# Kernel optimization log

Hardware: AMD Instinct MI355X
Metric: run time of the kernel (lower is better)

## Reference

```python
"""Bidirectional hybrid encoder trunk: DEPTH layers of parallel head groups.

Each layer (sandwich RMSNorm around both sub-layers):
  h   = RMSNorm_pre(x)
  p   = h @ W_in   (one combined projection, columns partitioned among head groups)
  A: order-2 bidirectional Hyena on 256 channels (width-3 centred short conv, implicit
     FFN filters x exponential-decay window, FFT long convolutions, two gates)
  B: GQA, 8 query heads / 2 kv heads of 64, per-head q/k RMSNorm, 2-D axial rotary
  C: MLA, 4 heads, q rank 256, kv rank 128, nope 64 + decoupled shared rotary key 32, v 64
  y   = concat(RMSNorm(A), RMSNorm(B), RMSNorm(C)) @ W_out
  x  += RMSNorm_post(y)
  x  += RMSNorm_post(ConvGLU(RMSNorm_pre(x)))   gelu(dwconv3(h W_g)) * dwconv3(h W_u) -> W_down
Input x: (BATCH, SEQ, D_MODEL) float32. Output: (BATCH, SEQ, D_MODEL).
"""
import math
import jax, jax.numpy as jnp
from jax import lax
import numpy as np

D_MODEL = 1024
BATCH = 2
SEQ = 8192
DEPTH = 2

GRID_W = 64
Q_BLOCK = 128
NORM_EPS = 1e-6
ROPE_THETA = 10000.0

HY_D = 256
HY_ORDER = 2
HY_EMB = 33
HY_BANDS = (HY_EMB - 1) // 2
HY_FILTER_HIDDEN = 64
HY_DECAY_TARGET = 1e-2
HY_FAST_DECAY_PCT = 0.3
HY_SLOW_DECAY_PCT = 1.5

GQA_HEADS = 8
GQA_KV_HEADS = 2
GQA_HEAD_DIM = 64

MLA_HEADS = 4
MLA_Q_RANK = 256
MLA_KV_RANK = 128
MLA_NOPE_DIM = 64
MLA_ROPE_DIM = 32
MLA_V_DIM = 64

D_MIX = HY_D + GQA_HEADS * GQA_HEAD_DIM + MLA_HEADS * MLA_V_DIM

D_FF = 2816

IN_SPLITS = ((HY_ORDER + 1) * HY_D, GQA_HEADS * GQA_HEAD_DIM, GQA_KV_HEADS * GQA_HEAD_DIM,
             GQA_KV_HEADS * GQA_HEAD_DIM, MLA_Q_RANK, MLA_KV_RANK, MLA_ROPE_DIM)
D_IN = 1952


F32 = jnp.float32


def rms_norm(x, g):
    xf = x.astype(F32)
    y = xf * lax.rsqrt(jnp.mean(xf * xf, axis=-1, keepdims=True) + NORM_EPS)
    return (y * g.astype(F32)).astype(x.dtype)


def dwconv3(x, w, b):
    xp = jnp.pad(x, ((0, 0), (1, 1), (0, 0)))
    return xp[:, :-2] * w[0] + xp[:, 1:-1] * w[1] + xp[:, 2:] * w[2] + b


def axial_rope_tables(row_idx, col_idx, rot_dim):
    n_axis = rot_dim // 4
    inv = ROPE_THETA ** (-jnp.arange(n_axis, dtype=F32) / n_axis)
    ang = jnp.concatenate([row_idx[:, None].astype(F32) * inv,
                           col_idx[:, None].astype(F32) * inv], axis=-1)
    return jnp.cos(ang), jnp.sin(ang)


def apply_rope(x, cos, sin):
    x1, x2 = jnp.split(x.astype(F32), 2, axis=-1)
    return jnp.concatenate([x1 * cos - x2 * sin, x1 * sin + x2 * cos], axis=-1).astype(x.dtype)


def hyena_position_features(L):
    t = jnp.linspace(0.0, 1.0, L, dtype=F32)[:, None]
    w = 2.0 * math.pi * jnp.arange(L, dtype=F32)[:, None] / L
    f = jnp.linspace(1e-4, HY_BANDS - 1, HY_BANDS, dtype=F32)[None, :]
    z = jnp.concatenate([t, jnp.cos(f * w), -jnp.sin(f * w)], axis=-1)
    max_decay = math.log(HY_DECAY_TARGET) / HY_FAST_DECAY_PCT
    min_decay = math.log(HY_DECAY_TARGET) / HY_SLOW_DECAY_PCT
    deltas = jnp.linspace(min_decay, max_decay, HY_D, dtype=F32)
    window = jnp.exp(-t * jnp.abs(deltas)[None, :])
    return z, window


def hyena_filters(z, window, w1, b1, f1, w2, b2, f2, w3):
    h = jnp.sin(f1.astype(F32) * (z @ w1.astype(F32) + b1.astype(F32)))
    h = jnp.sin(f2.astype(F32) * (h @ w2.astype(F32) + b2.astype(F32)))
    h = (h @ w3.astype(F32)).reshape(-1, HY_ORDER, 2, HY_D)
    return h * window[:, None, None, :]


def bidir_fftconv(u, h_fwd, h_bwd, skip):
    L = u.shape[1]
    k = jnp.concatenate([h_fwd, h_bwd[::-1]], axis=0)
    uf = jnp.fft.rfft(u.astype(F32), n=2 * L, axis=1)
    kf = jnp.fft.rfft(k, axis=0)
    y = jnp.fft.irfft(uf * kf[None], n=2 * L, axis=1)[:, :L]
    return (y + u.astype(F32) * skip.astype(F32)).astype(u.dtype)


def hyena_mixer(u, conv_w, conv_b, filters, skip):
    uc = dwconv3(u, conv_w, conv_b)
    v, x1, x2 = jnp.split(uc, 3, axis=-1)
    z = v
    for i, gate in enumerate((x1, x2)):
        z = gate * bidir_fftconv(z, filters[:, i, 0], filters[:, i, 1], skip[i])
    return z


def gqa_attention(q, k, v, scale):
    B, L, Hq, d = q.shape
    Hkv = k.shape[2]
    G = Hq // Hkv
    nb = L // Q_BLOCK
    qb = q.reshape(B, nb, Q_BLOCK, Hkv, G, d).transpose(1, 0, 3, 4, 2, 5)

    def one_block(qi):
        s = jnp.einsum('bkgqd,bskd->bkgqs', qi, k, preferred_element_type=F32) * scale
        p = jax.nn.softmax(s, axis=-1).astype(v.dtype)
        return jnp.einsum('bkgqs,bskd->bkgqd', p, v)

    o = lax.map(one_block, qb)
    return o.transpose(1, 0, 4, 2, 3, 5).reshape(B, L, Hq * d)


def mla_attention(q_nope, q_pe, k_nope, k_pe, v, scale):
    B, L, H, dn = q_nope.shape
    dr = q_pe.shape[-1]
    dv = v.shape[-1]
    nb = L // Q_BLOCK
    qn = q_nope.reshape(B, nb, Q_BLOCK, H, dn).transpose(1, 0, 3, 2, 4)
    qr = q_pe.reshape(B, nb, Q_BLOCK, H, dr).transpose(1, 0, 3, 2, 4)

    def one_block(args):
        qn_i, qr_i = args
        s = (jnp.einsum('bhqd,bshd->bhqs', qn_i, k_nope, preferred_element_type=F32)
             + jnp.einsum('bhqr,bsr->bhqs', qr_i, k_pe, preferred_element_type=F32)) * scale
        p = jax.nn.softmax(s, axis=-1).astype(v.dtype)
        return jnp.einsum('bhqs,bshd->bhqd', p, v)

    o = lax.map(one_block, (qn, qr))
    return o.transpose(1, 0, 3, 2, 4).reshape(B, L, H * dv)


def setup_inputs(seed: int = 0) -> dict:
    key = jax.random.key(seed)
    ks = jax.random.split(key, 30)

    def nrm(k, shape, scale):
        return jax.random.normal(k, shape, F32) * scale

    def gain(k, n):
        return 1.0 + 0.05 * jax.random.normal(k, (DEPTH, n), F32)

    hy_cols = (HY_ORDER + 1) * HY_D
    return {
        'x': nrm(ks[0], (BATCH, SEQ, D_MODEL), 1.0),
        'mix_pre_norm': gain(ks[1], D_MODEL),
        'w_in': nrm(ks[2], (DEPTH, D_MODEL, D_IN), D_MODEL ** -0.5),
        'hy_conv_w': nrm(ks[3], (DEPTH, 3, hy_cols), 3 ** -0.5),
        'hy_conv_b': nrm(ks[4], (DEPTH, hy_cols), 0.01),
        'hy_filt_w1': nrm(ks[5], (DEPTH, HY_EMB, HY_FILTER_HIDDEN), HY_EMB ** -0.5),
        'hy_filt_b1': nrm(ks[6], (DEPTH, HY_FILTER_HIDDEN), 0.1),
        'hy_filt_freq1': gain(ks[7], HY_FILTER_HIDDEN),
        'hy_filt_w2': nrm(ks[8], (DEPTH, HY_FILTER_HIDDEN, HY_FILTER_HIDDEN), HY_FILTER_HIDDEN ** -0.5),
        'hy_filt_b2': nrm(ks[9], (DEPTH, HY_FILTER_HIDDEN), 0.1),
        'hy_filt_freq2': gain(ks[10], HY_FILTER_HIDDEN),
        'hy_filt_w3': nrm(ks[11], (DEPTH, HY_FILTER_HIDDEN, HY_ORDER * 2 * HY_D), HY_FILTER_HIDDEN ** -0.5),
        'hy_skip': nrm(ks[12], (DEPTH, HY_ORDER, HY_D), 0.5),
        'gqa_q_norm': gain(ks[13], GQA_HEAD_DIM),
        'gqa_k_norm': gain(ks[14], GQA_HEAD_DIM),
        'mla_q_a_norm': gain(ks[15], MLA_Q_RANK),
        'mla_w_uq': nrm(ks[16], (DEPTH, MLA_Q_RANK, MLA_HEADS * (MLA_NOPE_DIM + MLA_ROPE_DIM)), MLA_Q_RANK ** -0.5),
        'mla_kv_a_norm': gain(ks[17], MLA_KV_RANK),
        'mla_w_ukv': nrm(ks[18], (DEPTH, MLA_KV_RANK, MLA_HEADS * (MLA_NOPE_DIM + MLA_V_DIM)), MLA_KV_RANK ** -0.5),
        'hy_out_norm': gain(ks[19], HY_D),
        'gqa_out_norm': gain(ks[20], GQA_HEADS * GQA_HEAD_DIM),
        'mla_out_norm': gain(ks[21], MLA_HEADS * MLA_V_DIM),
        'w_out': nrm(ks[22], (DEPTH, D_MIX, D_MODEL), D_MIX ** -0.5),
        'mix_post_norm': gain(ks[23], D_MODEL),
        'ffn_pre_norm': gain(ks[24], D_MODEL),
        'w_up': nrm(ks[25], (DEPTH, D_MODEL, 2 * D_FF), D_MODEL ** -0.5),
        'ffn_conv_w': nrm(ks[26], (DEPTH, 3, 2 * D_FF), 3 ** -0.5),
        'ffn_conv_b': nrm(ks[27], (DEPTH, 2 * D_FF), 0.01),
        'w_down': nrm(ks[28], (DEPTH, D_FF, D_MODEL), D_FF ** -0.5),
        'ffn_post_norm': gain(ks[29], D_MODEL),
    }


def reference(x, mix_pre_norm, w_in, hy_conv_w, hy_conv_b, hy_filt_w1, hy_filt_b1, hy_filt_freq1,
              hy_filt_w2, hy_filt_b2, hy_filt_freq2, hy_filt_w3, hy_skip, gqa_q_norm, gqa_k_norm,
              mla_q_a_norm, mla_w_uq, mla_kv_a_norm, mla_w_ukv, hy_out_norm, gqa_out_norm,
              mla_out_norm, w_out, mix_post_norm, ffn_pre_norm, w_up, ffn_conv_w, ffn_conv_b,
              w_down, ffn_post_norm):
    B, L, _ = x.shape
    rows = L // GRID_W
    row_idx = jnp.broadcast_to(jnp.arange(rows)[:, None], (rows, GRID_W)).reshape(L)
    col_idx = jnp.broadcast_to(jnp.arange(GRID_W)[None, :], (rows, GRID_W)).reshape(L)

    cos_g, sin_g = axial_rope_tables(row_idx, col_idx, GQA_HEAD_DIM)
    cos_m, sin_m = axial_rope_tables(row_idx, col_idx, MLA_ROPE_DIM)
    z_pos, window = hyena_position_features(L)
    offsets = [int(o) for o in np.cumsum(IN_SPLITS)[:-1]]

    for l in range(DEPTH):
        h = rms_norm(x, mix_pre_norm[l])
        proj = h @ w_in[l]
        hy_in, gq, gk, gv, mq, mkv, mkr = jnp.split(proj, offsets, axis=-1)

        filters = hyena_filters(z_pos, window, hy_filt_w1[l], hy_filt_b1[l], hy_filt_freq1[l],
                                hy_filt_w2[l], hy_filt_b2[l], hy_filt_freq2[l], hy_filt_w3[l])
        y_hy = hyena_mixer(hy_in, hy_conv_w[l], hy_conv_b[l], filters, hy_skip[l])

        q = rms_norm(gq.reshape(B, L, GQA_HEADS, GQA_HEAD_DIM), gqa_q_norm[l])
        k = rms_norm(gk.reshape(B, L, GQA_KV_HEADS, GQA_HEAD_DIM), gqa_k_norm[l])
        q = apply_rope(q, cos_g[:, None, :], sin_g[:, None, :])
        k = apply_rope(k, cos_g[:, None, :], sin_g[:, None, :])
        v = gv.reshape(B, L, GQA_KV_HEADS, GQA_HEAD_DIM)
        y_gqa = gqa_attention(q, k, v, GQA_HEAD_DIM ** -0.5)

        cq = rms_norm(mq, mla_q_a_norm[l])
        qm = (cq @ mla_w_uq[l]).reshape(B, L, MLA_HEADS, MLA_NOPE_DIM + MLA_ROPE_DIM)
        q_nope, q_pe = jnp.split(qm, [MLA_NOPE_DIM], axis=-1)
        q_pe = apply_rope(q_pe, cos_m[:, None, :], sin_m[:, None, :])
        ckv = rms_norm(mkv, mla_kv_a_norm[l])
        kv = (ckv @ mla_w_ukv[l]).reshape(B, L, MLA_HEADS, MLA_NOPE_DIM + MLA_V_DIM)
        k_nope, v_m = jnp.split(kv, [MLA_NOPE_DIM], axis=-1)
        k_pe = apply_rope(mkr, cos_m, sin_m)
        y_mla = mla_attention(q_nope, q_pe, k_nope, k_pe, v_m,
                              (MLA_NOPE_DIM + MLA_ROPE_DIM) ** -0.5)

        groups = jnp.concatenate([rms_norm(y_hy, hy_out_norm[l]),
                                  rms_norm(y_gqa, gqa_out_norm[l]),
                                  rms_norm(y_mla, mla_out_norm[l])], axis=-1)
        x = x + rms_norm(groups @ w_out[l], mix_post_norm[l])

        h = rms_norm(x, ffn_pre_norm[l])
        up = dwconv3(h @ w_up[l], ffn_conv_w[l], ffn_conv_b[l])
        gate, val = jnp.split(up, 2, axis=-1)
        f = (jax.nn.gelu(gate, approximate=True) * val) @ w_down[l]
        x = x + rms_norm(f, ffn_post_norm[l])
    return x
```

## Files before the change

kernel.hip:

```cpp
#include <hip/hip_runtime.h>
#include <hip/hip_cooperative_groups.h>
#include <cstdio>
#include <cstdint>
namespace cg = cooperative_groups;

typedef unsigned short bf16_t;
typedef short bf16x8 __attribute__((ext_vector_type(8)));
typedef float f32x4 __attribute__((ext_vector_type(4)));
typedef float f32x16 __attribute__((ext_vector_type(16)));
typedef unsigned u32x2 __attribute__((ext_vector_type(2)));
typedef unsigned u32x4 __attribute__((ext_vector_type(4)));

#define DI __device__ __forceinline__
#ifndef REP_ATTN
#define REP_ATTN 1
#endif
#ifndef REP_HY
#define REP_HY 1
#endif
#ifndef REP_GEMM
#define REP_GEMM 1
#endif
#ifndef REP_PRO
#define REP_PRO 1
// ... 11 lines not shown
constexpr size_t O_BAR = 8 * MiB + 896 * 1024;
constexpr size_t O_WOUT = 9 * MiB, O_WUP = 13 * MiB, O_WDOWN = 35 * MiB, O_H2 = 46 * MiB;
constexpr size_t O_R1 = 50 * MiB;
constexpr size_t O_HYT = 114 * MiB;
constexpr size_t O_PROJB = 162 * MiB;
constexpr size_t O_HYOUT = 186 * MiB;
constexpr size_t O_QG = 199 * MiB, O_KG = 215 * MiB, O_VGT = 219 * MiB, O_QM = 223 * MiB, O_KM = 235 * MiB, O_VMT = 247 * MiB;
constexpr size_t O_XN = 223 * MiB;
constexpr size_t O_SLOTS = 255 * MiB;
constexpr size_t LDS_BYTES = 150 * 1024;

struct Params { const float* in[30]; float* out; unsigned char* ws; };

typedef __bf16 bf16v2_t __attribute__((ext_vector_type(2)));
typedef float f32v2_t __attribute__((ext_vector_type(2)));
DI bf16_t f2bf(float x) { const __bf16 b = (__bf16)x; return __builtin_bit_cast(bf16_t, b); }
DI float bf2f(bf16_t v) { return __uint_as_float(((unsigned)v) << 16); }
DI unsigned pack2(float lo, float hi) { const f32v2_t v = {lo, hi}; const bf16v2_t b = __builtin_convertvector(v, bf16v2_t); return __builtin_bit_cast(unsigned, b); }
DI float wave_sum(float v) {
#pragma unroll
    for (int o = 32; o >= 1; o >>= 1) v += __shfl_xor(v, o);
    return v;
}
DI int tid_fresh() { int t = threadIdx.x; asm volatile("" : "+v"(t)); return t; }
DI void fast_sincos(float ang, float* s, float* c) {
    float rev = ang * 0.15915494309189535f; rev -= rintf(rev);
    *s = __builtin_amdgcn_sinf(rev); *c = __builtin_amdgcn_cosf(rev);
}
DI int perm16(int t) { return (t & ~15) | (t & 3) | (((t >> 3) & 1) << 2) | (((t >> 2) & 1) << 3); }

DI void convT(unsigned char* lds, const float* __restrict__ W, int K, int N, int Npad, const float* __restrict__ gain, bf16_t* __restrict__ dst, int mode) {
    float* tile = (float*)lds;
    const int tid = tid_fresh();
    const int nkt = K >> 6, nnt = Npad >> 6;
    for (int u = blockIdx.x; u < nkt * nnt; u += gridDim.x) {
        const int kt = u % nkt, ntile = u / nkt;
        const int k0 = kt * 64, n0 = ntile * 64;
        int src0 = n0;
        if (mode == 1) { const int jt = n0 >> 7, half = (n0 >> 6) & 1; src0 = half ? 2816 + 64 * jt : 64 * jt; }
        const bool valid = (mode == 1) || (n0 < N);
#pragma unroll
        for (int i = 0; i < 8; ++i) {
            const int kk = (tid >> 6) + 8 * i, nn = tid & 63;
            float v = 0.f;
            if (valid && (src0 + nn) < N) v = W[(size_t)(k0 + kk) * N + src0 + nn] * (gain ? gain[k0 + kk] : 1.0f);
            tile[kk * 65 + nn] = v;
        }
        __syncthreads();
        {
            const int nn = tid >> 3, kb = (tid & 7) * 8;
            u32x4 w;
            w.x = pack2(tile[(kb + 0) * 65 + nn], tile[(kb + 1) * 65 + nn]);
            w.y = pack2(tile[(kb + 2) * 65 + nn], tile[(kb + 3) * 65 + nn]);
            w.z = pack2(tile[(kb + 4) * 65 + nn], tile[(kb + 5) * 65 + nn]);
            w.w = pack2(tile[(kb + 6) * 65 + nn], tile[(kb + 7) * 65 + nn]);
            *(u32x4*)(dst + (size_t)(n0 + nn) * K + k0 + kb) = w;
        }
        __syncthreads();
    }
}

DI void hy_h2_phase(unsigned char* lds, const Params& p) {
    float* zs = (float*)lds;
    float* h1s = zs + 8 * 36;
    const int tid = tid_fresh(), rr = tid >> 6, j = tid & 63;
    float* h2 = (float*)(p.ws + O_H2);
    for (int u = blockIdx.x; u < 2 * (L_ / 8); u += gridDim.x) {
        const int l = u / (L_ / 8), t = (u % (L_ / 8)) * 8 + rr;
        if (j < 16) {
            const float w = 2.0f * 3.14159265358979323846f * (float)t / (float)L_;
            const float f = 1e-4f + (15.0f - 1e-4f) * (float)j / 15.0f;
            const float a = f * w;
            zs[rr * 36 + 1 + j] = cosf(a);
            zs[rr * 36 + 17 + j] = -sinf(a);
            if (j == 0) zs[rr * 36] = (float)t / (float)(L_ - 1);
        }
        __syncthreads();
        {
            const float* w1 = p.in[5] + (size_t)l * 33 * 64;
            float s = p.in[6][l * 64 + j];
#pragma unroll
            for (int e = 0; e < 33; ++e) s += zs[rr * 36 + e] * w1[e * 64 + j];
            h1s[rr * 64 + j] = sinf(p.in[7][l * 64 + j] * s);
        }
        __syncthreads();
        {
            const float* w2 = p.in[8] + (size_t)l * 64 * 64;
            float s = p.in[9][l * 64 + j];
#pragma unroll 8
// ... 123 lines not shown
}
DI void xcd_barrier(const XcdBarrier& b) {
    asm volatile("s_waitcnt vmcnt(0)" ::: "memory");
    __syncthreads();
    if (threadIdx.x == 0) {
        unsigned* bar = b.bar;
        __builtin_amdgcn_s_waitcnt(0);
        unsigned nloc = b.st[0], nx = b.st[1];
        if (nloc == 0u) { xcd_barrier_complete(bar, b.x, nloc, nx); b.st[0] = nloc; b.st[1] = nx; }
        const unsigned old = xb_add(&bar[XB_XSUB(b.x)], 1u);
        const unsigned gen = old / nloc;
        if (old + 1u == (gen + 1u) * nloc) {
            __builtin_amdgcn_fence(__ATOMIC_RELEASE, "agent");
            asm volatile("s_waitcnt vmcnt(0)" ::: "memory");
            const unsigned og = xb_add(&bar[XB_TOP], 1u);
            const unsigned tg = og / nx;
            if (og + 1u == (tg + 1u) * nx) xb_add(&bar[XB_TOPGEN], 1u);
            else XB_SPIN(xb_ld(&bar[XB_TOPGEN]) == tg, bar);
            __builtin_amdgcn_fence(__ATOMIC_ACQUIRE, "agent");
            xb_add(&bar[XB_XGEN(b.x)], 1u);
            asm volatile("s_waitcnt vmcnt(0)" ::: "memory");
        } else {
            XB_SPIN(xb_ld(&bar[XB_XGEN(b.x)]) == gen, bar);
            __builtin_amdgcn_fence(__ATOMIC_ACQUIRE, "agent");
            asm volatile("s_waitcnt vmcnt(0)" ::: "memory");
        }
    }
    __syncthreads();
}

DI int swz128(int row, int chunk) { return row * 128 + ((chunk ^ ((row >> 1) & 7)) << 4); }

template <bool OVL, class Epi>
DI void gemm_phase(unsigned char* lds, const bf16_t* __restrict__ A, int lda, const bf16_t* __restrict__ Bt, int K, int nMt, int nNt, const Epi& epi) {
    typedef __attribute__((address_space(3))) unsigned char lds_uc;
    lds_uc* ldsl = (lds_uc*)lds;
    const int tid = tid_fresh(), lane = tid & 63, wid = tid >> 6, wm = wid & 1, wn = wid >> 1;
    const int r16 = lane & 15, q4 = lane >> 4;
    const int nk = K >> 6;
    const int xr = (r16 >> 1) & 7;
    const int ab0 = (128 * wm + r16) * 128 + ((q4 ^ xr) << 4), ab1 = (128 * wm + r16) * 128 + (((4 + q4) ^ xr) << 4);
    const int bb0 = 32768 + (64 * wn + r16) * 128 + ((q4 ^ xr) << 4), bb1 = 32768 + (64 * wn + r16) * 128 + (((4 + q4) ^ xr) << 4);
#pragma unroll 1
    for (int rep = 0; rep < REP_GEMM; ++rep)
    for (int u = blockIdx.x; u < nMt * nNt; u += gridDim.x) {
        const int um = u % nMt, un = u / nMt;
        const bf16_t* ap[4]; const bf16_t* bp[4];
        int t0 = 0, bb = 0;
        if (OVL) { bb = um / 33; t0 = 254 * (um % 33) - 1; }
#pragma unroll
        for (int i = 0; i < 4; ++i) {
            const int P = (wid * 4 + i) * 64 + lane, row = P >> 3, c = (P & 7) ^ ((row >> 1) & 7);
            int grow;
            if (OVL) { int t = t0 + row; t = t < 0 ? 0 : (t > L_ - 1 ? L_ - 1 : t); grow = bb * L_ + t; }
            else grow = um * 256 + row;
            ap[i] = A + (size_t)grow * lda + c * 8;
            bp[i] = Bt + (size_t)(un * 256 + row) * K + c * 8;
        }
        f32x4 acc[8][4];
#pragma unroll
        for (int a = 0; a < 8; ++a)
#pragma unroll
            for (int b = 0; b < 4; ++b) acc[a][b] = (f32x4){0.f, 0.f, 0.f, 0.f};
#define G_ISSUE(bufoff) do { _Pragma("unroll") for (int i = 0; i < 4; ++i) { __builtin_amdgcn_global_load_lds((const unsigned*)ap[i], (__attribute__((address_space(3))) unsigned*)(ldsl + (bufoff) + (wid * 4 + i) * 1024), 16, 0, 0); ap[i] += 64; } \
                             _Pragma("unroll") for (int i = 0; i < 4; ++i) { __builtin_amdgcn_global_load_lds((const unsigned*)bp[i], (__attribute__((address_space(3))) unsigned*)(ldsl + (bufoff) + 32768 + (wid * 4 + i) * 1024), 16, 0, 0); bp[i] += 64; } } while (0)
        __syncthreads();
        G_ISSUE(0);
        asm volatile("s_waitcnt vmcnt(0)" ::: "memory");
        __builtin_amdgcn_s_barrier();
        asm volatile("" ::: "memory");
#pragma unroll 1
        for (int kt = 0; kt < nk; ++kt) {
            const int cb = (kt & 1) * 65536;
            if (kt + 1 < nk) G_ISSUE(65536 - cb);
            const unsigned char* lb = lds + cb;
#pragma unroll
            for (int ks = 0; ks < 2; ++ks) {
                bf16x8 af[4], bfr[4];
// ... 159 lines not shown
                        const float x1 = a[nt][i] * r, x2 = a[(nt < 3) ? nt + 1 : 3][i] * r;
                        o1[i] = x1 * cs - x2 * sn; o2[i] = x1 * sn + x2 * cs;
                    }
                    u32x2 w; w.x = pack2(o1[0], o1[1]); w.y = pack2(o1[2], o1[3]);
                    *(u32x2*)(dst + j) = w;
                    w.x = pack2(o2[0], o2[1]); w.y = pack2(o2[2], o2[3]);
                    *(u32x2*)(dst + j + 16) = w;
                }
            }
        }
    }
};
struct EpiUkv {
    static constexpr bool STAGED = false;
    bf16_t* Km; bf16_t* VmT; const float* rkv;
    DI void row(int tok, int colbase, int q4, const f32x4 (&a)[4]) const {
        const float r = rkv[tok];
        const int b = tok >> 13, t = tok & (L_ - 1);
#pragma unroll
        for (int nt = 0; nt < 4; ++nt) {
            const int col = colbase + 16 * nt + 4 * q4;
            const int head = col >> 7, j = col & 127;
            if (j < 64) {
                u32x2 w; w.x = pack2(a[nt][0] * r, a[nt][1] * r); w.y = pack2(a[nt][2] * r, a[nt][3] * r);
                *(u32x2*)(Km + ((size_t)(b * 4 + head) * L_ + t) * 96 + j) = w;
            } else {
#pragma unroll
                for (int i = 0; i < 4; ++i) VmT[((size_t)(b * 4 + head) * 64 + (j - 64 + i)) * L_ + perm16(t)] = f2bf(a[nt][i] * r);
            }
        }
    }
};
DI float gelu_tanh(float x) {
    const float u = 0.7978845608028654f * (x + 0.044715f * x * x * x);
    const float e = __expf(2.0f * u);
    const float th = 1.0f - 2.0f / (e + 1.0f);
    return 0.5f * x * (1.0f + th);
}
struct EpiUp {
    static constexpr bool STAGED = true;
    bf16_t* act; const float* cw; const float* cb;
    DI void staged(unsigned char* lds, const f32x4 (&acc)[8][4], int um, int un, int wm, int wn, int r16, int q4) const {
        float* st = (float*)lds;
        const int tid = threadIdx.x, j = tid & 63, seg = tid >> 6;
        const int bb = um / 33, t0 = 254 * (um % 33) - 1;
        const int r0 = 32 * seg;
#pragma unroll 1
        for (int hf = 0; hf < 2; ++hf) {
            if ((wn >> 1) == hf) {
#pragma unroll
                for (int mt = 0; mt < 8; ++mt)
#pragma unroll
                    for (int nt = 0; nt < 4; ++nt) *(f32x4*)(st + (128 * wm + 16 * mt + r16) * 132 + 64 * (wn & 1) + 16 * nt + 4 * q4) = acc[mt][nt];
            }
            __syncthreads();
            const int ch = 64 * (2 * un + hf) + j;
            const float g0 = cw[ch], g1 = cw[5632 + ch], g2 = cw[2 * 5632 + ch], gb = cb[ch];
            const float v0 = cw[2816 + ch], v1 = cw[5632 + 2816 + ch], v2 = cw[2 * 5632 + 2816 + ch], vb = cb[2816 + ch];
#define UPV(rr, cc) ((((rr) >= 0) && ((rr) <= 255) && (t0 + (rr) >= 0) && (t0 + (rr) < L_)) ? st[(rr) * 132 + (cc)] : 0.f)
            float gp = UPV(r0 - 1, j), vp = UPV(r0 - 1, 64 + j);
            float gc = UPV(r0, j), vc = UPV(r0, 64 + j);
#pragma unroll 4
            for (int i = 0; i < 32; ++i) {
                const int r = r0 + i;
                const float gn = UPV(r + 1, j), vn = UPV(r + 1, 64 + j);
                const int t = t0 + r;
                if (r >= 1 && r <= 254 && t < L_) {
                    const float cg = g0 * gp + g1 * gc + g2 * gn + gb;
                    const float cv = v0 * vp + v1 * vc + v2 * vn + vb;
                    act[(size_t)(bb * L_ + t) * 2816 + ch] = f2bf(gelu_tanh(cg) * cv);
                }
                gp = gc; gc = gn; vp = vc; vc = vn;
            }
#undef UPV
            __syncthreads();
        }
    }
};

DI void prep_phase(const Params& p, int l) {
    const int tid_ = tid_fresh(); const int lane = tid_ & 63, wid = tid_ >> 6;
    const bf16_t* projb = (const bf16_t*)(p.ws + O_PROJB);
    bf16_t* Qg = (bf16_t*)(p.ws + O_QG); bf16_t* Kg = (bf16_t*)(p.ws + O_KG); bf16_t* VgT = (bf16_t*)(p.ws + O_VGT);
    bf16_t* Km = (bf16_t*)(p.ws + O_KM);
    float* rq = (float*)(p.ws + O_RQ); float* rkv = (float*)(p.ws + O_RKV);
    const float* gq = p.in[13] + l * 64; const float* gk = p.in[14] + l * 64;
    const int hd = lane >> 3, sub = lane & 7;
    float gq1[4], gq2[4], gk1[4], gk2[4];
#pragma unroll
    for (int i = 0; i < 4; ++i) { gq1[i] = gq[4 * sub + i]; gq2[i] = gq[32 + 4 * sub + i]; gk1[i] = gk[4 * sub + i]; gk2[i] = gk[32 + 4 * sub + i]; }
    const float qscale = 0.125f * 1.4426950408889634f;
    for (int tok = blockIdx.x * 8 + wid; tok < T_; tok += gridDim.x * 8) {
        const int b = tok >> 13, t = tok & (L_ - 1);
        const bf16_t* pr = projb + (size_t)tok * 1184;
        float cs[4], sn[4];
#pragma unroll
        for (int i = 0; i < 4; ++i) {
            const int pp = 4 * sub + i;
            const float inv = __expf(-(float)(pp & 15) * (9.210340371976184f / 16.0f));
            const float ang = (float)((pp < 16) ? (t >> 6) : (t & 63)) * inv;
            fast_sincos(ang, &sn[i], &cs[i]);
        }
        {
            const u32x2 w1 = *(const u32x2*)(pr + hd * 64 + 4 * sub), w2 = *(const u32x2*)(pr + hd * 64 + 32 + 4 * sub);
            float x1[4] = {bf2f((bf16_t)(w1.x & 0xffff)), bf2f((bf16_t)(w1.x >> 16)), bf2f((bf16_t)(w1.y & 0xffff)), bf2f((bf16_t)(w1.y >> 16))};
            float x2[4] = {bf2f((bf16_t)(w2.x & 0xffff)), bf2f((bf16_t)(w2.x >> 16)), bf2f((bf16_t)(w2.y & 0xffff)), bf2f((bf16_t)(w2.y >> 16))};
            float ss = 0.f;
#pragma unroll
            for (int i = 0; i < 4; ++i) ss += x1[i] * x1[i] + x2[i] * x2[i];
// ... 168 lines not shown
    const float c1 = 0.9238795325112867f, s1 = 0.3826834323650898f, c2 = 0.7071067811865476f;
    float wr = 1.f, wi = 0.f;
    switch (k) {
        case 0: wr = 1.f; wi = 0.f; break;
        case 1: wr = c1; wi = -s1; break;
        case 2: wr = c2; wi = -c2; break;
        case 3: wr = s1; wi = -c1; break;
        case 4: wr = 0.f; wi = -1.f; break;
        case 6: wr = -c2; wi = -c2; break;
        case 9: wr = -c1; wi = s1; break;
        default: break;
    }
    if (INV) wi = -wi;
    return make_float2(v.x * wr - v.y * wi, v.x * wi + v.y * wr);
}
template <bool INV> DI void dft16(float2 (&x)[16]) {
#pragma unroll
    for (int b = 0; b < 4; ++b) dft4<INV>(x[b], x[b + 4], x[b + 8], x[b + 12]);
#pragma unroll
    for (int b = 1; b < 4; ++b)
#pragma unroll
        for (int pq = 1; pq < 4; ++pq) x[b + 4 * pq] = tw16<INV>(x[b + 4 * pq], b * pq);
#pragma unroll
    for (int pq = 0; pq < 4; ++pq) dft4<INV>(x[4 * pq], x[4 * pq + 1], x[4 * pq + 2], x[4 * pq + 3]);
#pragma unroll
    for (int a = 0; a < 4; ++a)
#pragma unroll
        for (int b = a + 1; b < 4; ++b) { const float2 tmp = x[4 * a + b]; x[4 * a + b] = x[4 * b + a]; x[4 * b + a] = tmp; }
}
template <bool INV> DI void pass_a(float2* Z, const float2* T1, int tid) {
#pragma unroll
    for (int i = 0; i < 8; ++i) {
        const int j = tid + 512 * i;
        float2 x0 = Z[pa(j)], x1 = Z[pa(j + 4096)], x2 = Z[pa(j + 8192)], x3 = Z[pa(j + 12288)];
        float2 w1 = tw16<false>(T1[j & 1023], i >> 1);
        if (INV) w1.y = -w1.y;
        const float2 w2 = cmul(w1, w1), w3 = cmul(w2, w1);
        if (!INV) { dft4<false>(x0, x1, x2, x3); x1 = cmul(x1, w1); x2 = cmul(x2, w2); x3 = cmul(x3, w3); }
        else { x1 = cmul(x1, w1); x2 = cmul(x2, w2); x3 = cmul(x3, w3); dft4<true>(x0, x1, x2, x3); }
        Z[pa(j)] = x0; Z[pa(j + 4096)] = x1; Z[pa(j + 8192)] = x2; Z[pa(j + 12288)] = x3;
    }
}
template <bool INV, int LS, int TS> DI void pass16(float2* Z, const float2* T1, int tid) {
#pragma unroll 1
    for (int i = 0; i < 2; ++i) {
        const int id = tid + 512 * i, j = id & ((1 << LS) - 1), base = (id >> LS) << (LS + 4);
        float2 x[16];
#pragma unroll
        for (int mm = 0; mm < 16; ++mm) x[mm] = Z[pa(base + j + (mm << LS))];
        float2 w1 = T1[j << TS];
        if (INV) w1.y = -w1.y;
        if (!INV) dft16<false>(x);
        float2 wq = w1;
#pragma unroll
        for (int qq = 1; qq < 16; ++qq) { x[qq] = cmul(x[qq], wq); wq = cmul(wq, w1); }
        if (INV) dft16<true>(x);
#pragma unroll
        for (int mm = 0; mm < 16; ++mm) Z[pa(base + j + (mm << LS))] = x[mm];
    }
}
DI void pass_d_store(const float2* Z, float2* __restrict__ Kf, int tid, float scale) {
#pragma unroll 1
    for (int i = 0; i < 2; ++i) {
        const int id = tid + 512 * i, base = id * 16;
        float2 x[16];
#pragma unroll
        for (int mm = 0; mm < 16; ++mm) x[mm] = Z[pa(base + mm)];
        dft16<false>(x);
#pragma unroll
        for (int mm = 0; mm < 16; mm += 2) *(f32x4*)(Kf + base + mm) = (f32x4){x[mm].x * scale, x[mm].y * scale, x[mm + 1].x * scale, x[mm + 1].y * scale};
    }
}
DI void pass_d_lds(float2* Z, int tid) {
#pragma unroll 1
    for (int i = 0; i < 2; ++i) {
        const int id = tid + 512 * i, base = id * 16;
        float2 x[16];
#pragma unroll
        for (int mm = 0; mm < 16; ++mm) x[mm] = Z[pa(base + mm)];
        dft16<false>(x);
#pragma unroll
        for (int mm = 0; mm < 16; ++mm) Z[pa(base + mm)] = x[mm];
    }
}
DI void pass_d_mul(float2* Z, const float2* __restrict__ Kf, int tid) {
#pragma unroll 1
    for (int i = 0; i < 2; ++i) {
        const int id = tid + 512 * i, base = id * 16;
        float2 x[16];
#pragma unroll
        for (int mm = 0; mm < 16; ++mm) x[mm] = Z[pa(base + mm)];
        dft16<false>(x);
#pragma unroll
        for (int mm = 0; mm < 16; mm += 2) {
            const f32x4 kk = *(const f32x4*)(Kf + base + mm);
            x[mm] = cmul(x[mm], make_float2(kk[0], kk[1])); x[mm + 1] = cmul(x[mm + 1], make_float2(kk[2], kk[3]));
        }
        dft16<true>(x);
#pragma unroll
        for (int mm = 0; mm < 16; ++mm) Z[pa(base + mm)] = x[mm];
    }
}
DI void fft_conv(float2* Z, const float2* T1, const float2* Kf, int tid) {
    pass_a<false>(Z, T1, tid); __syncthreads();
    pass16<false, 8, 2>(Z, T1, tid); __syncthreads();
    pass16<false, 4, 6>(Z, T1, tid); __syncthreads();
    pass_d_mul(Z, Kf, tid); __syncthreads();
    pass16<true, 4, 6>(Z, T1, tid); __syncthreads();
    pass16<true, 8, 2>(Z, T1, tid); __syncthreads();
    pass_a<true>(Z, T1, tid); __syncthreads();
}

DI void hyena_unit(unsigned char* lds, const Params& p, int l, int c) {
    float2* Z = (float2*)lds;
    float2* T1 = (float2*)(lds + 139264);
    const int tid = tid_fresh();
    const float* hyT = (const float*)(p.ws + O_HYT);
    float2* Kf0 = (float2*)(p.ws + O_R1) + (size_t)c * 32768;
    float2* Kf1 = Kf0 + 16384;
    bf16_t* hyout = (bf16_t*)(p.ws + O_HYOUT) + (size_t)c * T_;
    for (int k = tid; k < 1024; k += NTHR) { float sn, cs; sincospif((float)k * (1.0f / 8192.0f), &sn, &cs); T1[k] = make_float2(cs, -sn); }
    __syncthreads();
    {
        const float* taps = (const float*)Kf1;
#pragma unroll 4
        for (int t = tid; t < L_; t += NTHR) { Z[pa(t)] = make_float2(taps[t], taps[2 * L_ + t]); Z[pa(16383 - t)] = make_float2(taps[L_ + t], taps[3 * L_ + t]); }
        __syncthreads();
        pass_a<false>(Z, T1, tid); __syncthreads();
        pass16<false, 8, 2>(Z, T1, tid); __syncthreads();
        pass16<false, 4, 6>(Z, T1, tid); __syncthreads();
        pass_d_lds(Z, tid); __syncthreads();
        const float sc = 0.5f / 16384.0f;
#pragma unroll 2
// ... 170 lines not shown
                u32x4 w;
                w.x = pack2(tile[(kb + 0) * 65 + nn], tile[(kb + 1) * 65 + nn]);
                w.y = pack2(tile[(kb + 2) * 65 + nn], tile[(kb + 3) * 65 + nn]);
                w.z = pack2(tile[(kb + 4) * 65 + nn], tile[(kb + 5) * 65 + nn]);
                w.w = pack2(tile[(kb + 6) * 65 + nn], tile[(kb + 7) * 65 + nn]);
                *(u32x4*)(dst + (size_t)(n0 + nn) * 1024 + k0 + kb) = w;
            }
            __syncthreads();
        }
    }
#ifndef REP_MISC
#define REP_MISC 1
#endif
#pragma unroll 1
    for (int rep = 0; rep < REP_MISC; ++rep) { hy_h2_phase(lds, p);
    rownorm_phase(p.in[0], (bf16_t*)(ws + O_XN)); }
    XSYNC();


#pragma unroll 1
    for (int l = 0; l < 2; ++l) {
        {
            EpiIn e; e.hyT = (float*)(ws + O_HYT); e.projb = (bf16_t*)(ws + O_PROJB);
            gemm_phase<false>(lds, (const bf16_t*)(ws + O_XN), 1024, (const bf16_t*)(ws + O_WIN) + (size_t)l * 2048 * 1024, 1024, 64, 8, e);
        }
        XSYNC();
#pragma unroll 1
        for (int rep = 0; rep < REP_EW; ++rep) prep_phase(p, l);
#pragma unroll 1
        for (int rep = 0; rep < REP_MISC; ++rep) ft_phase(lds, p, l);
        XSYNC();
        {
            EpiUq e; e.Qm = (bf16_t*)(ws + O_QM); e.rq = (const float*)(ws + O_RQ); e.sc = 0.10206207261596577f * 1.4426950408889634f;
            gemm_phase<false>(lds, (const bf16_t*)(ws + O_PROJB) + 768, 1184, (const bf16_t*)(ws + O_WUQ) + (size_t)l * 512 * 256, 256, 64, 2, e);
            EpiUkv e2; e2.Km = (bf16_t*)(ws + O_KM); e2.VmT = (bf16_t*)(ws + O_VMT); e2.rkv = (const float*)(ws + O_RKV);
            gemm_phase<false>(lds, (const bf16_t*)(ws + O_PROJB) + 1024, 1184, (const bf16_t*)(ws + O_WUKV) + (size_t)l * 512 * 128, 128, 64, 2, e2);
        }
        XSYNC();
#pragma unroll 1
        for (int rep = 0; rep < REP_HY; ++rep)
        for (int c = blockIdx.x; c < 256; c += gridDim.x) hyena_unit(lds, p, l, c);
#pragma unroll 1
        for (int rep = 0; rep < REP_ATTN; ++rep)
        for (int u = blockIdx.x; u < 512; u += gridDim.x) {
            const int qt = u & 31, hh = (u >> 5) & 7, b = u >> 8, hk = hh >> 2;
            attn_unit<64>(lds, (const bf16_t*)(ws + O_QG) + ((size_t)(b * 8 + hh) * L_ + qt * 256) * 64,
                          (const bf16_t*)(ws + O_KG) + (size_t)(b * 2 + hk) * L_ * 64,
                          (const bf16_t*)(ws + O_VGT) + (size_t)(b * 2 + hk) * 64 * L_,
                          (bf16_t*)(ws + O_PROJB) + (size_t)(b * L_ + qt * 256) * 768 + hh * 64);
        }
#pragma unroll 1
        for (int rep = 0; rep < REP_ATTN; ++rep)
        for (int u = blockIdx.x; u < 256; u += gridDim.x) {
            const int qt = u & 31, hh = (u >> 5) & 3, b = u >> 7;
            attn_unit<96>(lds, (const bf16_t*)(ws + O_QM) + ((size_t)(b * 4 + hh) * L_ + qt * 256) * 96,
                          (const bf16_t*)(ws + O_KM) + (size_t)(b * 4 + hh) * L_ * 96,
                          (const bf16_t*)(ws + O_VMT) + (size_t)(b * 4 + hh) * 64 * L_,
                          (bf16_t*)(ws + O_PROJB) + (size_t)(b * L_ + qt * 256) * 768 + 512 + hh * 64);
        }
        XSYNC();
#pragma unroll 1
        for (int rep = 0; rep < REP_EW; ++rep) groups_phase(lds, p);
        XSYNC();
        if (gridDim.x == 256) {
            EpiResid e; e.xold = (l == 0) ? p.in[0] : p.out; e.xout = p.out; e.xn = (bf16_t*)(ws + O_XN); e.g = p.in[23] + l * 1024; e.slots = (float*)(ws + O_SLOTS); e.xb = xb; e.want_xn = true;
            gemm_phase<false>(lds, (const bf16_t*)(ws + O_HYT), 1024, (const bf16_t*)(ws + O_WOUT) + (size_t)l * 1024 * 1024, 1024, 64, 4, e);
            XSYNC();
        } else {
            EpiF32 e; e.C = (float*)(ws + O_R1); e.ldc = 1024;
// ... 47 lines not shown
```

Before: 2.952 ms.

## Vectorize weight transpose, restage FFN epilogue in bf16, pad FFT LDS, split MLA GEMMs

Several unrelated tweaks. The weight-conversion transpose now uses 256-wide tiles with vectorized f32x4 loads. The ConvGLU up-projection epilogue stages the accumulators once as bf16 in LDS and processes two channels per thread, where before it made two fp32 passes. GELU is rewritten as a sigmoid form using exp2 and rcp. The FFT passes switch to a padded LDS stride with direct offsets, and the two MLA up-projection GEMMs run concurrently on separate halves of the grid instead of one after the other. The risks are reduced epilogue precision from bf16 staging and the changed padded-layout assumptions.

```diff
diff --git a/kernel.hip b/kernel.hip
--- a/kernel.hip
+++ b/kernel.hip
@@ -67,29 +67,39 @@
 DI void convT(unsigned char* lds, const float* __restrict__ W, int K, int N, int Npad, const float* __restrict__ gain, bf16_t* __restrict__ dst, int mode) {
     float* tile = (float*)lds;
     const int tid = tid_fresh();
-    const int nkt = K >> 6, nnt = Npad >> 6;
+    const int nkt = K >> 6, nnt = Npad >> 8;
     for (int u = blockIdx.x; u < nkt * nnt; u += gridDim.x) {
         const int kt = u % nkt, ntile = u / nkt;
-        const int k0 = kt * 64, n0 = ntile * 64;
-        int src0 = n0;
-        if (mode == 1) { const int jt = n0 >> 7, half = (n0 >> 6) & 1; src0 = half ? 2816 + 64 * jt : 64 * jt; }
-        const bool valid = (mode == 1) || (n0 < N);
+        const int k0 = kt * 64, n0 = ntile * 256;
+        const int cl = 4 * (tid & 63);
+        int src = n0 + cl;
+        if (mode == 1) { const int nq = n0 + (cl & ~63), jt = nq >> 7, half = (nq >> 6) & 1; src = (half ? 2816 + 64 * jt : 64 * jt) + (cl & 63); }
+        const bool valid = src < N;
+        f32x4 v[8];
 #pragma unroll
         for (int i = 0; i < 8; ++i) {
-            const int kk = (tid >> 6) + 8 * i, nn = tid & 63;
-            float v = 0.f;
-            if (valid && (src0 + nn) < N) v = W[(size_t)(k0 + kk) * N + src0 + nn] * (gain ? gain[k0 + kk] : 1.0f);
-            tile[kk * 65 + nn] = v;
+            const int kk = (tid >> 6) + 8 * i;
+            v[i] = valid ? *(const f32x4*)(W + (size_t)(k0 + kk) * N + src) : (f32x4){0.f, 0.f, 0.f, 0.f};
+        }
+#pragma unroll
+        for (int i = 0; i < 8; ++i) {
+            const int kk = (tid >> 6) + 8 * i;
+            const float g = gain ? gain[k0 + kk] : 1.0f;
+            *(f32x4*)(tile + kk * 260 + cl) = v[i] * g;
         }
         __syncthreads();
         {
-            const int nn = tid >> 3, kb = (tid & 7) * 8;
-            u32x4 w;
-            w.x = pack2(tile[(kb + 0) * 65 + nn], tile[(kb + 1) * 65 + nn]);
-            w.y = pack2(tile[(kb + 2) * 65 + nn], tile[(kb + 3) * 65 + nn]);
-            w.z = pack2(tile[(kb + 4) * 65 + nn], tile[(kb + 5) * 65 + nn]);
-            w.w = pack2(tile[(kb + 6) * 65 + nn], tile[(kb + 7) * 65 + nn]);
-            *(u32x4*)(dst + (size_t)(n0 + nn) * K + k0 + kb) = w;
+            const int nn = tid >> 1, kh = (tid & 1) * 32;
+#pragma unroll
+            for (int c = 0; c < 4; ++c) {
+                const int kb = kh + 8 * c;
+                u32x4 w;
+                w.x = pack2(tile[(kb + 0) * 260 + nn], tile[(kb + 1) * 260 + nn]);
+                w.y = pack2(tile[(kb + 2) * 260 + nn], tile[(kb + 3) * 260 + nn]);
+                w.z = pack2(tile[(kb + 4) * 260 + nn], tile[(kb + 5) * 260 + nn]);
+                w.w = pack2(tile[(kb + 6) * 260 + nn], tile[(kb + 7) * 260 + nn]);
+                *(u32x4*)(dst + (size_t)(n0 + nn) * K + k0 + kb) = w;
+            }
         }
         __syncthreads();
     }
@@ -279,7 +289,8 @@
 DI int swz128(int row, int chunk) { return row * 128 + ((chunk ^ ((row >> 1) & 7)) << 4); }
 
 template <bool OVL, class Epi>
-DI void gemm_phase(unsigned char* lds, const bf16_t* __restrict__ A, int lda, const bf16_t* __restrict__ Bt, int K, int nMt, int nNt, const Epi& epi) {
+DI void gemm_phase(unsigned char* lds, const bf16_t* __restrict__ A, int lda, const bf16_t* __restrict__ Bt, int K, int nMt, int nNt, const Epi& epi, int bid = -1, int nb = 0) {
+    if (bid < 0) { bid = blockIdx.x; nb = gridDim.x; }
     typedef __attribute__((address_space(3))) unsigned char lds_uc;
     lds_uc* ldsl = (lds_uc*)lds;
     const int tid = tid_fresh(), lane = tid & 63, wid = tid >> 6, wm = wid & 1, wn = wid >> 1;
@@ -290,7 +301,7 @@
     const int bb0 = 32768 + (64 * wn + r16) * 128 + ((q4 ^ xr) << 4), bb1 = 32768 + (64 * wn + r16) * 128 + (((4 + q4) ^ xr) << 4);
 #pragma unroll 1
     for (int rep = 0; rep < REP_GEMM; ++rep)
-    for (int u = blockIdx.x; u < nMt * nNt; u += gridDim.x) {
+    for (int u = bid; u < nMt * nNt; u += nb) {
         const int um = u % nMt, un = u / nMt;
         const bf16_t* ap[4]; const bf16_t* bp[4];
         int t0 = 0, bb = 0;
@@ -516,49 +527,58 @@
     }
 };
 DI float gelu_tanh(float x) {
-    const float u = 0.7978845608028654f * (x + 0.044715f * x * x * x);
-    const float e = __expf(2.0f * u);
-    const float th = 1.0f - 2.0f / (e + 1.0f);
-    return 0.5f * x * (1.0f + th);
+    const float x2 = x * x;
+    const float w = x * (-2.302208198f - 0.1029432397f * x2);
+    return x * __builtin_amdgcn_rcpf(1.0f + __builtin_amdgcn_exp2f(w));
 }
 struct EpiUp {
     static constexpr bool STAGED = true;
     bf16_t* act; const float* cw; const float* cb;
     DI void staged(unsigned char* lds, const f32x4 (&acc)[8][4], int um, int un, int wm, int wn, int r16, int q4) const {
-        float* st = (float*)lds;
-        const int tid = threadIdx.x, j = tid & 63, seg = tid >> 6;
+        bf16_t* st = (bf16_t*)lds;
+#pragma unroll
+        for (int mt = 0; mt < 8; ++mt)
+#pragma unroll
+            for (int nt = 0; nt < 4; ++nt) {
+                u32x2 w; w.x = pack2(acc[mt][nt][0], acc[mt][nt][1]); w.y = pack2(acc[mt][nt][2], acc[mt][nt][3]);
+                *(u32x2*)(st + (128 * wm + 16 * mt + r16) * 264 + 64 * wn + 16 * nt + 4 * q4) = w;
+            }
+        __syncthreads();
+        const int tid = threadIdx.x, jp = tid & 31, hf = (tid >> 5) & 1, seg = __builtin_amdgcn_readfirstlane(tid >> 6);
         const int bb = um / 33, t0 = 254 * (um % 33) - 1;
         const int r0 = 32 * seg;
-#pragma unroll 1
-        for (int hf = 0; hf < 2; ++hf) {
-            if ((wn >> 1) == hf) {
-#pragma unroll
-                for (int mt = 0; mt < 8; ++mt)
-#pragma unroll
-                    for (int nt = 0; nt < 4; ++nt) *(f32x4*)(st + (128 * wm + 16 * mt + r16) * 132 + 64 * (wn & 1) + 16 * nt + 4 * q4) = acc[mt][nt];
-            }
-            __syncthreads();
-            const int ch = 64 * (2 * un + hf) + j;
-            const float g0 = cw[ch], g1 = cw[5632 + ch], g2 = cw[2 * 5632 + ch], gb = cb[ch];
-            const float v0 = cw[2816 + ch], v1 = cw[5632 + 2816 + ch], v2 = cw[2 * 5632 + 2816 + ch], vb = cb[2816 + ch];
-#define UPV(rr, cc) ((((rr) >= 0) && ((rr) <= 255) && (t0 + (rr) >= 0) && (t0 + (rr) < L_)) ? st[(rr) * 132 + (cc)] : 0.f)
-            float gp = UPV(r0 - 1, j), vp = UPV(r0 - 1, 64 + j);
-            float gc = UPV(r0, j), vc = UPV(r0, 64 + j);
+        const int ch = 64 * (2 * un + hf) + 2 * jp;
+        float g0[2], g1[2], g2[2], gb[2], v0[2], v1[2], v2[2], vb[2];
+#pragma unroll
+        for (int e = 0; e < 2; ++e) {
+            g0[e] = cw[ch + e]; g1[e] = cw[5632 + ch + e]; g2[e] = cw[2 * 5632 + ch + e]; gb[e] = cb[ch + e];
+            v0[e] = cw[2816 + ch + e]; v1[e] = cw[5632 + 2816 + ch + e]; v2[e] = cw[2 * 5632 + 2816 + ch + e]; vb[e] = cb[2816 + ch + e];
+        }
+        const int rlo = (t0 < 0) ? -t0 : 0, rhi = (L_ - 1 - t0 < 255) ? (L_ - 1 - t0) : 255;
+        const bf16_t* sp = st + r0 * 264 + 128 * hf + 2 * jp;
+        const bool pv = (r0 - 1 >= rlo) && (r0 - 1 <= rhi), cvd = (r0 >= rlo) && (r0 <= rhi);
+        unsigned gpw = pv ? *(const unsigned*)(sp - 264) : 0u, vpw = pv ? *(const unsigned*)(sp - 264 + 64) : 0u;
+        unsigned gcw = cvd ? *(const unsigned*)sp : 0u, vcw = cvd ? *(const unsigned*)(sp + 64) : 0u;
+        bf16_t* dst = act + (size_t)(bb * L_ + t0 + r0) * 2816 + ch;
+#define LO(w) __uint_as_float((w) << 16)
+#define HI(w) __uint_as_float((w) & 0xffff0000u)
 #pragma unroll 4
-            for (int i = 0; i < 32; ++i) {
-                const int r = r0 + i;
-                const float gn = UPV(r + 1, j), vn = UPV(r + 1, 64 + j);
-                const int t = t0 + r;
-                if (r >= 1 && r <= 254 && t < L_) {
-                    const float cg = g0 * gp + g1 * gc + g2 * gn + gb;
-                    const float cv = v0 * vp + v1 * vc + v2 * vn + vb;
-                    act[(size_t)(bb * L_ + t) * 2816 + ch] = f2bf(gelu_tanh(cg) * cv);
-                }
-                gp = gc; gc = gn; vp = vc; vc = vn;
-            }
-#undef UPV
-            __syncthreads();
-        }
+        for (int i = 0; i < 32; ++i) {
+            const int r = r0 + i;
+            const bool nv = (r + 1 >= rlo) && (r + 1 <= rhi);
+            const unsigned gnw = nv ? *(const unsigned*)(sp + (i + 1) * 264) : 0u, vnw = nv ? *(const unsigned*)(sp + (i + 1) * 264 + 64) : 0u;
+            if (r >= 1 && r <= 254 && r <= rhi) {
+                const float cg0 = g0[0] * LO(gpw) + g1[0] * LO(gcw) + g2[0] * LO(gnw) + gb[0];
+                const float cv0 = v0[0] * LO(vpw) + v1[0] * LO(vcw) + v2[0] * LO(vnw) + vb[0];
+                const float cg1 = g0[1] * HI(gpw) + g1[1] * HI(gcw) + g2[1] * HI(gnw) + gb[1];
+                const float cv1 = v0[1] * HI(vpw) + v1[1] * HI(vcw) + v2[1] * HI(vnw) + vb[1];
+                *(unsigned*)(dst + (size_t)i * 2816) = pack2(gelu_tanh(cg0) * cv0, gelu_tanh(cg1) * cv1);
+            }
+            gpw = gcw; gcw = gnw; vpw = vcw; vcw = vnw;
+        }
+#undef LO
+#undef HI
+        __syncthreads();
     }
 };
 
@@ -793,22 +813,24 @@
 #pragma unroll
     for (int i = 0; i < 8; ++i) {
         const int j = tid + 512 * i;
-        float2 x0 = Z[pa(j)], x1 = Z[pa(j + 4096)], x2 = Z[pa(j + 8192)], x3 = Z[pa(j + 12288)];
+        float2* zp = Z + pa(j);
+        float2 x0 = zp[0], x1 = zp[4352], x2 = zp[8704], x3 = zp[13056];
         float2 w1 = tw16<false>(T1[j & 1023], i >> 1);
         if (INV) w1.y = -w1.y;
         const float2 w2 = cmul(w1, w1), w3 = cmul(w2, w1);
         if (!INV) { dft4<false>(x0, x1, x2, x3); x1 = cmul(x1, w1); x2 = cmul(x2, w2); x3 = cmul(x3, w3); }
         else { x1 = cmul(x1, w1); x2 = cmul(x2, w2); x3 = cmul(x3, w3); dft4<true>(x0, x1, x2, x3); }
-        Z[pa(j)] = x0; Z[pa(j + 4096)] = x1; Z[pa(j + 8192)] = x2; Z[pa(j + 12288)] = x3;
+        zp[0] = x0; zp[4352] = x1; zp[8704] = x2; zp[13056] = x3;
     }
 }
 template <bool INV, int LS, int TS> DI void pass16(float2* Z, const float2* T1, int tid) {
 #pragma unroll 1
     for (int i = 0; i < 2; ++i) {
         const int id = tid + 512 * i, j = id & ((1 << LS) - 1), base = (id >> LS) << (LS + 4);
+        float2* zp = Z + pa(base + j);
         float2 x[16];
 #pragma unroll
-        for (int mm = 0; mm < 16; ++mm) x[mm] = Z[pa(base + j + (mm << LS))];
+        for (int mm = 0; mm < 16; ++mm) x[mm] = zp[mm * ((1 << LS) + (1 << (LS - 4)))];
         float2 w1 = T1[j << TS];
         if (INV) w1.y = -w1.y;
         if (!INV) dft16<false>(x);
@@ -817,7 +839,7 @@
         for (int qq = 1; qq < 16; ++qq) { x[qq] = cmul(x[qq], wq); wq = cmul(wq, w1); }
         if (INV) dft16<true>(x);
 #pragma unroll
-        for (int mm = 0; mm < 16; ++mm) Z[pa(base + j + (mm << LS))] = x[mm];
+        for (int mm = 0; mm < 16; ++mm) zp[mm * ((1 << LS) + (1 << (LS - 4)))] = x[mm];
     }
 }
 DI void pass_d_store(const float2* Z, float2* __restrict__ Kf, int tid, float scale) {
@@ -826,7 +848,7 @@
         const int id = tid + 512 * i, base = id * 16;
         float2 x[16];
 #pragma unroll
-        for (int mm = 0; mm < 16; ++mm) x[mm] = Z[pa(base + mm)];
+        for (int mm = 0; mm < 16; ++mm) x[mm] = Z[17 * id + mm];
         dft16<false>(x);
 #pragma unroll
         for (int mm = 0; mm < 16; mm += 2) *(f32x4*)(Kf + base + mm) = (f32x4){x[mm].x * scale, x[mm].y * scale, x[mm + 1].x * scale, x[mm + 1].y * scale};
@@ -838,10 +860,10 @@
         const int id = tid + 512 * i, base = id * 16;
         float2 x[16];
 #pragma unroll
-        for (int mm = 0; mm < 16; ++mm) x[mm] = Z[pa(base + mm)];
+        for (int mm = 0; mm < 16; ++mm) x[mm] = Z[17 * id + mm];
         dft16<false>(x);
 #pragma unroll
-        for (int mm = 0; mm < 16; ++mm) Z[pa(base + mm)] = x[mm];
+        for (int mm = 0; mm < 16; ++mm) Z[17 * id + mm] = x[mm];
     }
 }
 DI void pass_d_mul(float2* Z, const float2* __restrict__ Kf, int tid) {
@@ -850,7 +872,7 @@
         const int id = tid + 512 * i, base = id * 16;
         float2 x[16];
 #pragma unroll
-        for (int mm = 0; mm < 16; ++mm) x[mm] = Z[pa(base + mm)];
+        for (int mm = 0; mm < 16; ++mm) x[mm] = Z[17 * id + mm];
         dft16<false>(x);
 #pragma unroll
         for (int mm = 0; mm < 16; mm += 2) {
@@ -859,7 +881,7 @@
         }
         dft16<true>(x);
 #pragma unroll
-        for (int mm = 0; mm < 16; ++mm) Z[pa(base + mm)] = x[mm];
+        for (int mm = 0; mm < 16; ++mm) Z[17 * id + mm] = x[mm];
     }
 }
 DI void fft_conv(float2* Z, const float2* T1, const float2* Kf, int tid) {
@@ -1096,9 +1118,10 @@
         XSYNC();
         {
             EpiUq e; e.Qm = (bf16_t*)(ws + O_QM); e.rq = (const float*)(ws + O_RQ); e.sc = 0.10206207261596577f * 1.4426950408889634f;
-            gemm_phase<false>(lds, (const bf16_t*)(ws + O_PROJB) + 768, 1184, (const bf16_t*)(ws + O_WUQ) + (size_t)l * 512 * 256, 256, 64, 2, e);
+            const int hb = gridDim.x >> 1;
+            if ((int)blockIdx.x < hb) gemm_phase<false>(lds, (const bf16_t*)(ws + O_PROJB) + 768, 1184, (const bf16_t*)(ws + O_WUQ) + (size_t)l * 512 * 256, 256, 64, 2, e, blockIdx.x, hb);
             EpiUkv e2; e2.Km = (bf16_t*)(ws + O_KM); e2.VmT = (bf16_t*)(ws + O_VMT); e2.rkv = (const float*)(ws + O_RKV);
-            gemm_phase<false>(lds, (const bf16_t*)(ws + O_PROJB) + 1024, 1184, (const bf16_t*)(ws + O_WUKV) + (size_t)l * 512 * 128, 128, 64, 2, e2);
+            if ((int)blockIdx.x >= hb) gemm_phase<false>(lds, (const bf16_t*)(ws + O_PROJB) + 1024, 1184, (const bf16_t*)(ws + O_WUKV) + (size_t)l * 512 * 128, 128, 64, 2, e2, blockIdx.x - hb, gridDim.x - hb);
         }
         XSYNC();
 #pragma unroll 1
```

Measured after the change: 2.798 ms. -5.2%, faster.
